# Performance work log

Measured on AMD Instinct MI355X. Metric: run time of the kernel, lower is better.

## Reference

```python
"""Hybrid decoder layer: parallel head groups (multi-scale causal pooling mixer + MoBA block-sparse attention)
sharing one combined input projection and one output projection, followed by 4-head cross-attention into
256 memory tokens and a dense SwiGLU FFN. Post-LayerNorm with DeepNorm residual scaling, NoPE.

Inputs:  x   (BATCH, SEQ, D_MODEL) float32   residual stream
         mem (BATCH, 256, D_MODEL) float32   memory tokens
         per-layer parameters stacked over a leading DEPTH axis.
Output:  (BATCH, SEQ, D_MODEL)
"""
import jax, jax.numpy as jnp
from jax import lax

D_MODEL = 1024
BATCH = 16
SEQ = 4096
DEPTH = 1

MEM_LEN = 256
POOL_WIDTH = D_MODEL // 2
POOL_WINDOWS = (2, 4, 8, 16)
POOL_GROUP = POOL_WIDTH // len(POOL_WINDOWS)
ATTN_WIDTH = D_MODEL - POOL_WIDTH
ATTN_HEAD_DIM = 64
ATTN_HEADS = ATTN_WIDTH // ATTN_HEAD_DIM
IN_WIDTH = POOL_WIDTH + 3 * ATTN_WIDTH
MOBA_BLOCK = 256
MOBA_TOPK = 3
Q_CHUNK = 16
XATTN_HEADS = 4
XATTN_HEAD_DIM = D_MODEL // XATTN_HEADS
D_FF = -(-8 * D_MODEL // (3 * 256)) * 256
DEEPNORM_ALPHA = (2.0 * DEPTH) ** 0.25
DEEPNORM_BETA = (8.0 * DEPTH) ** -0.25
LN_EPS = 1e-5


def layer_norm(x, g, b):
    xf = x.astype(jnp.float32)
    mu = jnp.mean(xf, axis=-1, keepdims=True)
    var = jnp.mean(jnp.square(xf - mu), axis=-1, keepdims=True)
    return ((xf - mu) * lax.rsqrt(var + LN_EPS) * g + b).astype(x.dtype)


def multiscale_pool(u, w_pool, pool_scale):
    """u: (B,S,POOL_WIDTH). Causal trailing-window mean minus token, per-group linear, per-channel scale."""
    B_, S_, _ = u.shape
    uf = u.astype(jnp.float32)
    cs = jnp.pad(jnp.cumsum(uf, axis=1), ((0, 0), (1, 0), (0, 0)))
    t = jnp.arange(S_)
    groups = []
    for g, w in enumerate(POOL_WINDOWS):
        sl = slice(g * POOL_GROUP, (g + 1) * POOL_GROUP)
        c_hi = cs[:, 1:, sl]
        c_lo = jnp.pad(cs[:, :S_ + 1 - w, sl], ((0, 0), (w - 1, 0), (0, 0)))
        count = jnp.minimum(t + 1, w).astype(jnp.float32)[None, :, None]
        groups.append((c_hi - c_lo) / count - uf[..., sl])
    pooled = jnp.stack(groups, axis=2)
    mixed = jnp.einsum('bsgc,gcd->bsgd', pooled, w_pool.astype(jnp.float32))
    return (mixed.reshape(B_, S_, POOL_WIDTH) * pool_scale).astype(u.dtype)


def moba_attention(q, k, v):
    """q,k,v: (B,S,H,Dh). Each query attends to its own block (causal) plus the top-k fully-past
    blocks ranked by q . mean(k over block); selected blocks' keys/values are gathered."""
    B_, S_, H, Dh = q.shape
    nb = -(-S_ // MOBA_BLOCK)
    s_pad = nb * MOBA_BLOCK
    pad = ((0, 0), (0, s_pad - S_), (0, 0), (0, 0))
    q, k, v = [jnp.pad(a, pad).transpose(0, 2, 1, 3) for a in (q, k, v)]
    kb = k.reshape(B_, H, nb, MOBA_BLOCK, Dh)
    vb = v.reshape(B_, H, nb, MOBA_BLOCK, Dh)
    k_mean = jnp.mean(kb.astype(jnp.float32), axis=3)
    topk = min(MOBA_TOPK, nb - 1)
    scale = ATTN_HEAD_DIM ** -0.5
    n_chunks = -(-S_ // Q_CHUNK)
    gather_blocks = jax.vmap(jax.vmap(lambda tab, ix: tab[ix]))

    def chunk_fn(ci):
        q0 = ci * Q_CHUNK
        blk = q0 // MOBA_BLOCK
        qc = lax.dynamic_slice_in_dim(q, q0, Q_CHUNK, axis=2)
        k_own = lax.dynamic_slice_in_dim(k, blk * MOBA_BLOCK, MOBA_BLOCK, axis=2)
        v_own = lax.dynamic_slice_in_dim(v, blk * MOBA_BLOCK, MOBA_BLOCK, axis=2)
        qpos = q0 + jnp.arange(Q_CHUNK)
        kpos = blk * MOBA_BLOCK + jnp.arange(MOBA_BLOCK)
        s_own = jnp.einsum('bhqd,bhkd->bhqk', qc, k_own,
                           preferred_element_type=jnp.float32) * scale
        s_own = jnp.where(kpos[None, :] <= qpos[:, None], s_own, -jnp.inf)
        if topk > 0:
            gate = jnp.einsum('bhqd,bhnd->bhqn', qc.astype(jnp.float32), k_mean)
            gate = jnp.where(jnp.arange(nb) < blk, gate, -jnp.inf)
            _, idx = lax.top_k(gate, topk)
            valid = idx < blk
            k_sel = gather_blocks(kb, idx)
            v_sel = gather_blocks(vb, idx)
            s_sel = jnp.einsum('bhqd,bhqnkd->bhqnk', qc, k_sel,
                               preferred_element_type=jnp.float32) * scale
            s_sel = jnp.where(valid[..., None], s_sel, -jnp.inf)
            s_sel = s_sel.reshape(B_, H, Q_CHUNK, topk * MOBA_BLOCK)
            p = jax.nn.softmax(jnp.concatenate([s_sel, s_own], axis=-1), axis=-1)
            p_sel = p[..., :topk * MOBA_BLOCK].reshape(B_, H, Q_CHUNK, topk, MOBA_BLOCK)
            p_own = p[..., topk * MOBA_BLOCK:]
            o = (jnp.einsum('bhqnk,bhqnkd->bhqd', p_sel.astype(v.dtype), v_sel,
                            preferred_element_type=jnp.float32)
                 + jnp.einsum('bhqk,bhkd->bhqd', p_own.astype(v.dtype), v_own,
                              preferred_element_type=jnp.float32))
        else:
            p_own = jax.nn.softmax(s_own, axis=-1)
            o = jnp.einsum('bhqk,bhkd->bhqd', p_own.astype(v.dtype), v_own,
                           preferred_element_type=jnp.float32)
        return o.astype(q.dtype)

    out = lax.map(chunk_fn, jnp.arange(n_chunks))
    out = out.transpose(1, 0, 3, 2, 4).reshape(B_, n_chunks * Q_CHUNK, H, Dh)
    return out[:, :S_]


def memory_cross_attention(h, mem, w_xq, w_xkv, w_xo):
    B_, S_, D = h.shape
    M = mem.shape[1]
    q = (h @ w_xq).reshape(B_, S_, XATTN_HEADS, XATTN_HEAD_DIM)
    kv = mem @ w_xkv
    k = kv[..., :D].reshape(B_, M, XATTN_HEADS, XATTN_HEAD_DIM)
    v = kv[..., D:].reshape(B_, M, XATTN_HEADS, XATTN_HEAD_DIM)
    s = jnp.einsum('bshd,bmhd->bhsm', q, k,
                   preferred_element_type=jnp.float32) * (XATTN_HEAD_DIM ** -0.5)
    p = jax.nn.softmax(s, axis=-1)
    o = jnp.einsum('bhsm,bmhd->bshd', p.astype(v.dtype), v).reshape(B_, S_, D)
    return o @ w_xo


def swiglu(h, w_gate, w_up, w_down):
    return (jax.nn.silu(h @ w_gate) * (h @ w_up)) @ w_down


def setup_inputs(seed: int = 0) -> dict:
    key = jax.random.key(seed)
    ks = jax.random.split(key, 20)
    f32 = jnp.float32
    nrm = lambda k, shape, s: jax.random.normal(k, shape, f32) * s
    L, D = DEPTH, D_MODEL
    return {
        "x": nrm(ks[0], (BATCH, SEQ, D), 1.0),
        "mem": nrm(ks[1], (BATCH, MEM_LEN, D), 1.0),
        "w_in": nrm(ks[2], (L, D, IN_WIDTH), D ** -0.5),
        "w_pool": nrm(ks[3], (L, len(POOL_WINDOWS), POOL_GROUP, POOL_GROUP), POOL_GROUP ** -0.5),
        "pool_scale": 1.0 + nrm(ks[4], (L, POOL_WIDTH), 0.02),
        "w_out": nrm(ks[5], (L, D, D), D ** -0.5 * DEEPNORM_BETA),
        "ln1_g": 1.0 + nrm(ks[6], (L, D), 0.02),
        "ln1_b": nrm(ks[7], (L, D), 0.02),
        "w_xq": nrm(ks[8], (L, D, D), D ** -0.5),
        "w_xkv": nrm(ks[9], (L, D, 2 * D), D ** -0.5),
        "w_xo": nrm(ks[10], (L, D, D), D ** -0.5 * DEEPNORM_BETA),
        "ln2_g": 1.0 + nrm(ks[11], (L, D), 0.02),
        "ln2_b": nrm(ks[12], (L, D), 0.02),
        "w_gate": nrm(ks[13], (L, D, D_FF), D ** -0.5),
        "w_up": nrm(ks[14], (L, D, D_FF), D ** -0.5),
        "w_down": nrm(ks[15], (L, D_FF, D), D_FF ** -0.5 * DEEPNORM_BETA),
        "ln3_g": 1.0 + nrm(ks[16], (L, D), 0.02),
        "ln3_b": nrm(ks[17], (L, D), 0.02),
    }


def reference(x, mem, w_in, w_pool, pool_scale, w_out, ln1_g, ln1_b, w_xq, w_xkv, w_xo,
              ln2_g, ln2_b, w_gate, w_up, w_down, ln3_g, ln3_b):
    B_, S_, _ = x.shape
    h = x
    for l in range(DEPTH):
        z = h @ w_in[l]
        u = z[..., :POOL_WIDTH]
        q = z[..., POOL_WIDTH:POOL_WIDTH + ATTN_WIDTH].reshape(B_, S_, ATTN_HEADS, ATTN_HEAD_DIM)
        k = z[..., POOL_WIDTH + ATTN_WIDTH:POOL_WIDTH + 2 * ATTN_WIDTH].reshape(B_, S_, ATTN_HEADS, ATTN_HEAD_DIM)
        v = z[..., POOL_WIDTH + 2 * ATTN_WIDTH:].reshape(B_, S_, ATTN_HEADS, ATTN_HEAD_DIM)
        pool_out = multiscale_pool(u, w_pool[l], pool_scale[l])
        attn_out = moba_attention(q, k, v).reshape(B_, S_, ATTN_WIDTH)
        mix = jnp.concatenate([pool_out, attn_out], axis=-1) @ w_out[l]
        h = layer_norm(DEEPNORM_ALPHA * h + mix, ln1_g[l], ln1_b[l])
        h = layer_norm(DEEPNORM_ALPHA * h + memory_cross_attention(h, mem, w_xq[l], w_xkv[l], w_xo[l]),
                       ln2_g[l], ln2_b[l])
        h = layer_norm(DEEPNORM_ALPHA * h + swiglu(h, w_gate[l], w_up[l], w_down[l]),
                       ln3_g[l], ln3_b[l])
    return h
```

## Files before the change

### kernel.hip

```cpp
#include <hip/hip_runtime.h>
#include <hip/hip_cooperative_groups.h>
#include <cstdio>
#include <cstdint>
namespace cg = cooperative_groups;

#ifndef N_LAUNCH_MODE
#define N_LAUNCH_MODE 0
#endif

#define LAS __attribute__((address_space(3)))
typedef unsigned short bf16_t;
typedef short bf16x8 __attribute__((ext_vector_type(8)));
typedef short s16x4 __attribute__((ext_vector_type(4)));
typedef float f32x4 __attribute__((ext_vector_type(4)));
typedef float f32x2 __attribute__((ext_vector_type(2)));
typedef unsigned u32x4 __attribute__((ext_vector_type(4)));
typedef unsigned u32x2 __attribute__((ext_vector_type(2)));

constexpr int BATCH = 16, SEQ = 4096, DM = 1024, TOK = BATCH * SEQ;
constexpr int MEMLEN = 256, MEMROWS = BATCH * MEMLEN;
constexpr int INW = 2048, DFF = 2816, NBLK = SEQ / 256;
constexpr float ALPHA = 1.189207115002721f;
constexpr float LN_EPS = 1e-5f;
constexpr float LOG2E = 1.4426950408889634f;

constexpr size_t MiB = 1u << 20;
constexpr size_t WS_KM = 0;
constexpr size_t WS_CTL = 1 * MiB, CTL_BYTES = 16384;
constexpr size_t WS_WIN = 2 * MiB, WS_WOUT = 6 * MiB, WS_WXQ = 8 * MiB, WS_WXKV = 10 * MiB, WS_WXO = 14 * MiB, WS_WGU = 16 * MiB, WS_WDN = 27 * MiB, WS_WPOOL = 33 * MiB;
constexpr size_t WS_MEMB = 34 * MiB, WS_MEMKV = 42 * MiB;
constexpr size_t WS_XB = 64 * MiB;
constexpr size_t WS_Z = 192 * MiB;
constexpr size_t WS_MIX = 448 * MiB;
constexpr size_t WS_HF = 192 * MiB;
constexpr size_t WS_PST1 = 576 * MiB, WS_PST2 = 584 * MiB;
constexpr size_t WS_CDX = 60 * MiB, WS_CDG = 60 * MiB + 65536;
constexpr size_t WS_CDB = 60 * MiB + 131072;
constexpr size_t WS_BTM = 592 * MiB, WS_BTN = 624 * MiB;
constexpr size_t WS_END = 656 * MiB;

typedef __bf16 bf16x2_t __attribute__((ext_vector_type(2)));
__device__ __forceinline__ unsigned cvt_pk_bf16(float lo, float hi) { f32x2 v = {lo, hi}; bf16x2_t b = __builtin_convertvector(v, bf16x2_t); return __builtin_bit_cast(unsigned, b); }
__device__ __forceinline__ float xmax16(float v) { auto r = __builtin_amdgcn_permlane16_swap(__float_as_uint(v), __float_as_uint(v), false, false); return fmaxf(__uint_as_float(r[0]), __uint_as_float(r[1])); }
__device__ __forceinline__ float xmax32(float v) { auto r = __builtin_amdgcn_permlane32_swap(__float_as_uint(v), __float_as_uint(v), false, false); return fmaxf(__uint_as_float(r[0]), __uint_as_float(r[1])); }
__device__ __forceinline__ float xsum16(float v) { auto r = __builtin_amdgcn_permlane16_swap(__float_as_uint(v), __float_as_uint(v), false, false); return __uint_as_float(r[0]) + __uint_as_float(r[1]); }
__device__ __forceinline__ float xsum32(float v) { auto r = __builtin_amdgcn_permlane32_swap(__float_as_uint(v), __float_as_uint(v), false, false); return __uint_as_float(r[0]) + __uint_as_float(r[1]); }
__device__ __forceinline__ float bf2f(unsigned short b) { return __uint_as_float(((unsigned)b) << 16); }
__device__ __forceinline__ float wave_sum(float v) {
#pragma unroll
    for (int o = 1; o < 64; o <<= 1) v += __shfl_xor(v, o);
    return v;
}

namespace pg8 {
constexpr int BM = 256, BK = 64, HALF = 128, HTB = HALF * BK * 2, STAGE_BYTES = 8 * HTB, NXCD = 8, WGM = 4;
__host__ __device__ __forceinline__ int lds_byte(int r, int c) { const int st = (r >> 4) * 2 + (c >> 5), rr = r & 15, cc = c & 31, ob = rr * 64 + cc * 2; return st * 1024 + (ob ^ (((ob >> 9) & 1) << 5)); }
__host__ __device__ __forceinline__ void stage_rc(int b, int& R, int& C) { const int st = b / 1024, sb = b % 1024, swz = sb ^ (((sb >> 9) & 1) << 5); R = (st >> 1) * 16 + swz / 64; C = (st & 1) * 32 + (swz % 64) / 2; }
__host__ __device__ __forceinline__ int perm32(int rho) { const int n = rho >> 4, i = rho & 15; return 8 * (i >> 2) + 4 * n + (i & 3); }

struct Unit { int pm, pn; };
struct Gemm { const bf16_t* A; const bf16_t* Bt; int M, N, K; int lda = 0, ldb = 0, mode = 0; size_t s1 = 0; };
__device__ __forceinline__ void unit_ptrs(const Gemm& g, const Unit& u, const char*& cA, const char*& cB) {
    const int lda = g.lda ? g.lda : g.K, ldb = g.ldb ? g.ldb : g.K;
    if (g.mode <= 1) { cA = (const char*)g.A + (size_t)u.pm * BM * lda * 2; cB = (const char*)g.Bt + (size_t)u.pn * BM * ldb * 2 + (g.mode == 1 ? (size_t)(u.pm >> 4) * g.s1 : 0); }
    else if (g.mode == 2) { cA = (const char*)g.A + (size_t)(u.pm >> 2) * 256 * lda * 2 + (size_t)(u.pm & 3) * 512; cB = (const char*)g.Bt + (size_t)u.pn * BM * ldb * 2 + (size_t)(u.pm & 3) * 512; }
    else { cA = (const char*)g.A + (size_t)u.pn * BM * lda * 2 + (size_t)(u.pm & 3) * 512; cB = (const char*)g.Bt + (size_t)(u.pm >> 2) * 256 * ldb * 2 + (size_t)(u.pm & 3) * 512; }
}

struct StaticOrder {
    int nM, nN, nwg, G, c, wgm;
    __device__ void init(int M, int N, int G_, int c_, int wgm_ = WGM) { nM = M / BM; nN = N / BM; nwg = nM * nN; G = G_; c = c_; wgm = wgm_; }
    __device__ bool next(int i, Unit& u) const {
        const long L = (long)i * G + c; if (L >= nwg) return false;
        int wgid = (int)L; { const int q = nwg / NXCD, r = nwg % NXCD, xcd = wgid % NXCD, off = wgid / NXCD; wgid = (xcd < r ? xcd * (q + 1) : r * (q + 1) + (xcd - r) * q) + off; }
        const int nig = wgm * nN, gid = wgid / nig, fm = gid * wgm, gsz = (nM - fm) < wgm ? (nM - fm) : wgm;
        u.pm = fm + ((wgid % nig) % gsz); u.pn = (wgid % nig) / gsz; return true;
    }
};

struct EpiBf16 {
    static constexpr bool PERM = true;
    bf16_t* O; int ldc;
    __device__ __forceinline__ void operator()(const f32x4 (&acc)[2][2][4][2], const Unit& u, int wr, int wc, int fr, int fq) const {
        const int row0 = u.pm * BM + wr * 64 + fr; const int col0 = u.pn * BM + wc * 32 + 8 * fq;
#pragma unroll
        for (int ai = 0; ai < 2; ++ai)
#pragma unroll
            for (int m = 0; m < 4; ++m) { bf16_t* rowp = O + (size_t)(row0 + ai * HALF + m * 16) * ldc + col0;
#pragma unroll
                for (int bj = 0; bj < 2; ++bj) { const f32x4 v0 = acc[ai][bj][m][0], v1 = acc[ai][bj][m][1];
                    u32x4 w; w.x = cvt_pk_bf16(v0[0], v0[1]); w.y = cvt_pk_bf16(v0[2], v0[3]); w.z = cvt_pk_bf16(v1[0], v1[1]); w.w = cvt_pk_bf16(v1[2], v1[3]);
                    *(u32x4*)(rowp + bj * HALF) = w; } }
    }
};
__device__ __forceinline__ void row_stats(const float* pst, int row, int fq, float& mu, float& rstd) {
    const f32x4 a = *(const f32x4*)(pst + (size_t)row * 32 + 8 * fq), b = *(const f32x4*)(pst + (size_t)row * 32 + 8 * fq + 4);
    float s1 = (a[0] + a[2]) + (b[0] + b[2]), s2 = (a[1] + a[3]) + (b[1] + b[3]);
    s1 = xsum32(xsum16(s1)); s2 = xsum32(xsum16(s2));
    mu = s1 * (1.0f / 1024.0f); const float var = s2 * (1.0f / 1024.0f) - mu * mu; rstd = 1.0f / sqrtf(var + LN_EPS);
}
template <bool HAS_LN, bool HAS_OUT> struct EpiResStat {
    static constexpr bool PERM = true;
    const bf16_t* R; bf16_t* YB; int ldc; float alpha; const float* st_in; const float* g; const float* b; float* st_out;
    __device__ __forceinline__ void operator()(const f32x4 (&acc)[2][2][4][2], const Unit& u, int wr, int wc, int fr, int fq) const {
        const int row0 = u.pm * BM + wr * 64 + fr; const int col0 = u.pn * BM + wc * 32 + 8 * fq;
        f32x4 gv[2][2], bv[2][2];
        if (HAS_LN) {
#pragma unroll
            for (int bj = 0; bj < 2; ++bj)
#pragma unroll
                for (int n = 0; n < 2; ++n) { gv[bj][n] = *(const f32x4*)(g + col0 + bj * HALF + 4 * n); bv[bj][n] = *(const f32x4*)(b + col0 + bj * HALF + 4 * n); }
        }
#pragma unroll
        for (int ai = 0; ai < 2; ++ai)
#pragma unroll
            for (int m = 0; m < 4; ++m) { const int row = row0 + ai * HALF + m * 16; const size_t off = (size_t)row * ldc + col0;
                float mu = 0.f, rs = 1.f; if (HAS_LN) row_stats(st_in, row, fq, mu, rs);
                float s1 = 0.f, s2 = 0.f;
#pragma unroll
                for (int bj = 0; bj < 2; ++bj) { const u32x4 rr = *(const u32x4*)(R + off + bj * HALF);
                    f32x4 v0 = (f32x4){__uint_as_float(rr.x << 16), __uint_as_float(rr.x & 0xffff0000u), __uint_as_float(rr.y << 16), __uint_as_float(rr.y & 0xffff0000u)};
                    f32x4 v1 = (f32x4){__uint_as_float(rr.z << 16), __uint_as_float(rr.z & 0xffff0000u), __uint_as_float(rr.w << 16), __uint_as_float(rr.w & 0xffff0000u)};
                    if (HAS_LN) { v0 = (v0 - mu) * rs * gv[bj][0] + bv[bj][0]; v1 = (v1 - mu) * rs * gv[bj][1] + bv[bj][1]; }
                    const f32x4 y0 = v0 * alpha + acc[ai][bj][m][0], y1 = v1 * alpha + acc[ai][bj][m][1];
                    u32x4 w; w.x = cvt_pk_bf16(y0[0], y0[1]); w.y = cvt_pk_bf16(y0[2], y0[3]); w.z = cvt_pk_bf16(y1[0], y1[1]); w.w = cvt_pk_bf16(y1[2], y1[3]);
                    *(u32x4*)(YB + off + bj * HALF) = w;
                    s1 += ((y0[0] + y0[1]) + (y0[2] + y0[3])) + ((y1[0] + y1[1]) + (y1[2] + y1[3]));
                    s2 += ((y0[0] * y0[0] + y0[1] * y0[1]) + (y0[2] * y0[2] + y0[3] * y0[3])) + ((y1[0] * y1[0] + y1[1] * y1[1]) + (y1[2] * y1[2] + y1[3] * y1[3])); }
                if (HAS_OUT) { s1 = xsum32(xsum16(s1)); s2 = xsum32(xsum16(s2));
                    if (fq == 0) *(f32x2*)(st_out + (size_t)row * 32 + (u.pn * 4 + wc) * 2) = (f32x2){s1, s2}; } }
    }
};
struct EpiLnBf16 {
    static constexpr bool PERM = true;
    bf16_t* O; int ldc; const float* st_in; const float* cvec; const float* dvec;
    __device__ __forceinline__ void operator()(const f32x4 (&acc)[2][2][4][2], const Unit& u, int wr, int wc, int fr, int fq) const {
        const int row0 = u.pm * BM + wr * 64 + fr; const int col0 = u.pn * BM + wc * 32 + 8 * fq;
        f32x4 cv[2][2], dv[2][2];
#pragma unroll
        for (int bj = 0; bj < 2; ++bj)
#pragma unroll
            for (int n = 0; n < 2; ++n) { cv[bj][n] = *(const f32x4*)(cvec + col0 + bj * HALF + 4 * n); dv[bj][n] = *(const f32x4*)(dvec + col0 + bj * HALF + 4 * n); }
#pragma unroll
        for (int ai = 0; ai < 2; ++ai)
#pragma unroll
            for (int m = 0; m < 4; ++m) { const int row = row0 + ai * HALF + m * 16; bf16_t* rowp = O + (size_t)row * ldc + col0;
                float mu, rs; row_stats(st_in, row, fq, mu, rs);
#pragma unroll
                for (int bj = 0; bj < 2; ++bj) { const f32x4 v0 = (acc[ai][bj][m][0] - cv[bj][0] * mu) * rs + dv[bj][0], v1 = (acc[ai][bj][m][1] - cv[bj][1] * mu) * rs + dv[bj][1];
                    u32x4 w; w.x = cvt_pk_bf16(v0[0], v0[1]); w.y = cvt_pk_bf16(v0[2], v0[3]); w.z = cvt_pk_bf16(v1[0], v1[1]); w.w = cvt_pk_bf16(v1[2], v1[3]);
                    *(u32x4*)(rowp + bj * HALF) = w; } }
    }
};
struct EpiLnSwiGLU {
    static constexpr bool PERM = false;
    bf16_t* O; int ldc; const float* st_in; const float* cvec; const float* dvec;
    __device__ __forceinline__ void operator()(const f32x4 (&acc)[2][2][4][2], const Unit& u, int wr, int wc, int fr, int fq) const {
        const int row0 = u.pm * BM + wr * 64 + fr; const int col0 = u.pn * HALF + wc * 16 + 4 * fq; const int gcol0 = u.pn * BM + wc * 32 + 4 * fq;
        f32x4 cv[2][2], dv[2][2];
#pragma unroll
        for (int bj = 0; bj < 2; ++bj)
#pragma unroll
            for (int n = 0; n < 2; ++n) { cv[bj][n] = *(const f32x4*)(cvec + gcol0 + bj * HALF + 16 * n); dv[bj][n] = *(const f32x4*)(dvec + gcol0 + bj * HALF + 16 * n); }
#pragma unroll
        for (int ai = 0; ai < 2; ++ai)
#pragma unroll
            for (int m = 0; m < 4; ++m) { const int row = row0 + ai * HALF + m * 16; bf16_t* rowp = O + (size_t)row * ldc + col0;
                float mu, rs; row_stats(st_in, row, fq, mu, rs);
#pragma unroll
                for (int bj = 0; bj < 2; ++bj) { const f32x4 g = (acc[ai][bj][m][0] - cv[bj][0] * mu) * rs + dv[bj][0], up = (acc[ai][bj][m][1] - cv[bj][1] * mu) * rs + dv[bj][1]; float h[4];
#pragma unroll
                    for (int j = 0; j < 4; ++j) { const float s = g[j] * __builtin_amdgcn_rcpf(1.0f + __builtin_amdgcn_exp2f(-g[j] * LOG2E)); h[j] = s * up[j]; }
                    u32x2 w; w.x = cvt_pk_bf16(h[0], h[1]); w.y = cvt_pk_bf16(h[2], h[3]);
                    *(u32x2*)(rowp + bj * 64) = w; } }
    }
};

struct EpiPrep {
    static constexpr bool PERM = true;
    bf16_t* O; float scale; int omode;
    __device__ __forceinline__ void operator()(const f32x4 (&acc)[2][2][4][2], const Unit& u, int wr, int wc, int fr, int fq) const {
        bf16_t* base = (omode == 0) ? O + (size_t)u.pm * 256 * 1024 + u.pn * 256 : O + (size_t)(u.pm >> 2) * 1048576 + (size_t)u.pn * 256 * 1024 + (u.pm & 3) * 256;
        base += (size_t)(wr * 64 + fr) * 1024 + wc * 32 + 8 * fq;
#pragma unroll
        for (int ai = 0; ai < 2; ++ai)
#pragma unroll
            for (int m = 0; m < 4; ++m) { bf16_t* rowp = base + (size_t)(ai * HALF + m * 16) * 1024;
#pragma unroll
                for (int bj = 0; bj < 2; ++bj) { const f32x4 v0 = acc[ai][bj][m][0] * scale, v1 = acc[ai][bj][m][1] * scale;
                    u32x4 w; w.x = cvt_pk_bf16(v0[0], v0[1]); w.y = cvt_pk_bf16(v0[2], v0[3]); w.z = cvt_pk_bf16(v1[0], v1[1]); w.w = cvt_pk_bf16(v1[2], v1[3]);
                    *(u32x4*)(rowp + bj * HALF) = w; } }
    }
};
struct EpiSoftmaxP {
    static constexpr bool PERM = true;
    bf16_t* P; const float* st_in; const float* cb; const float* db; LAS float* xb;
    __device__ __forceinline__ void operator()(f32x4 (&acc)[2][2][4][2], const Unit& u, int wr, int wc, int fr, int fq) const {
        const int rl0 = wr * 64 + fr; const int col0 = u.pn * BM + wc * 32 + 8 * fq; const int bt = u.pm >> 4;
        {
            f32x4 cv[2][2], dv[2][2];
#pragma unroll
            for (int bj = 0; bj < 2; ++bj)
#pragma unroll
                for (int n = 0; n < 2; ++n) { cv[bj][n] = *(const f32x4*)(cb + bt * 1024 + col0 + bj * HALF + 4 * n); dv[bj][n] = *(const f32x4*)(db + bt * 1024 + col0 + bj * HALF + 4 * n); }
#pragma unroll
            for (int ai = 0; ai < 2; ++ai)
#pragma unroll
                for (int m = 0; m < 4; ++m) { const int rl = rl0 + ai * HALF + m * 16;
                    float mu, rs; row_stats(st_in, u.pm * BM + rl, fq, mu, rs);
                    float mx = -INFINITY;
#pragma unroll
                    for (int bj = 0; bj < 2; ++bj)
#pragma unroll
                        for (int n = 0; n < 2; ++n) { const f32x4 s = (acc[ai][bj][m][n] - cv[bj][n] * mu) * rs + dv[bj][n]; acc[ai][bj][m][n] = s;
                            mx = fmaxf(fmaxf(mx, s[0]), fmaxf(s[1], fmaxf(s[2], s[3]))); }
                    mx = xmax32(xmax16(mx));
                    if (fq == 0) xb[rl * 4 + wc] = mx; }
        }
        asm volatile("s_waitcnt lgkmcnt(0)" ::: "memory"); __builtin_amdgcn_s_barrier(); asm volatile("" ::: "memory");
#pragma unroll
        for (int ai = 0; ai < 2; ++ai)
#pragma unroll
            for (int m = 0; m < 4; ++m) { const int rl = rl0 + ai * HALF + m * 16;
                const f32x4 mm = *(const LAS f32x4*)(xb + rl * 4); const float rmax = fmaxf(fmaxf(mm[0], mm[1]), fmaxf(mm[2], mm[3])) * LOG2E;
                float sm = 0.f;
#pragma unroll
                for (int bj = 0; bj < 2; ++bj)
#pragma unroll
                    for (int n = 0; n < 2; ++n) { f32x4 p;
#pragma unroll
                        for (int j = 0; j < 4; ++j) p[j] = __builtin_amdgcn_exp2f(__builtin_fmaf(acc[ai][bj][m][n][j], LOG2E, -rmax));
                        acc[ai][bj][m][n] = p; sm += (p[0] + p[1]) + (p[2] + p[3]); }
                sm = xsum32(xsum16(sm));
                if (fq == 0) xb[1024 + rl * 4 + wc] = sm; }
        asm volatile("s_waitcnt lgkmcnt(0)" ::: "memory"); __builtin_amdgcn_s_barrier(); asm volatile("" ::: "memory");
#pragma unroll
        for (int ai = 0; ai < 2; ++ai)
#pragma unroll
            for (int m = 0; m < 4; ++m) { const int rl = rl0 + ai * HALF + m * 16;
                const f32x4 ss = *(const LAS f32x4*)(xb + 1024 + rl * 4); const float inv = 1.0f / ((ss[0] + ss[1]) + (ss[2] + ss[3]));
                bf16_t* rowp = P + (size_t)(u.pm * BM + rl) * 1024 + col0;
#pragma unroll
                for (int bj = 0; bj < 2; ++bj) { const f32x4 v0 = acc[ai][bj][m][0] * inv, v1 = acc[ai][bj][m][1] * inv;
                    u32x4 w; w.x = cvt_pk_bf16(v0[0], v0[1]); w.y = cvt_pk_bf16(v0[2], v0[3]); w.z = cvt_pk_bf16(v1[0], v1[1]); w.w = cvt_pk_bf16(v1[2], v1[3]);
                    *(u32x4*)(rowp + bj * HALF) = w; } }
// ... 544 lines not shown
    for (int q = 0; q < 4; ++q) {
        f32x4 v[4]; float s = 0.f;
#pragma unroll
        for (int j = 0; j < 2; ++j) { const u32x4 w = rr[q][j];
            v[2 * j] = (f32x4){__uint_as_float(w.x << 16), __uint_as_float(w.x & 0xffff0000u), __uint_as_float(w.y << 16), __uint_as_float(w.y & 0xffff0000u)};
            v[2 * j + 1] = (f32x4){__uint_as_float(w.z << 16), __uint_as_float(w.z & 0xffff0000u), __uint_as_float(w.w << 16), __uint_as_float(w.w & 0xffff0000u)}; }
#pragma unroll
        for (int c4 = 0; c4 < 4; ++c4) s += (v[c4][0] + v[c4][1]) + (v[c4][2] + v[c4][3]);
        const float mean = wave_sum(s) * (1.f / DM); float s2 = 0.f;
#pragma unroll
        for (int c4 = 0; c4 < 4; ++c4) { v[c4] = v[c4] - mean; s2 += (v[c4][0] * v[c4][0] + v[c4][1] * v[c4][1]) + (v[c4][2] * v[c4][2] + v[c4][3] * v[c4][3]); }
        const float rstd = 1.f / sqrtf(wave_sum(s2) * (1.f / DM) + LN_EPS);
#pragma unroll
        for (int c4 = 0; c4 < 4; ++c4) { const int ci = 512 * (c4 >> 1) + 8 * lane + 4 * (c4 & 1); *(f32x4*)(o + (size_t)q * ld + ci) = v[c4] * rstd * gg[c4] + bb[c4]; }
    }
}

#define XB_TMO      128
#define XB_XCNT(j)  (256  + 64 * (j))
#define XB_XSUB(j)  (1280 + 64 * (j))
#define XB_XGEN(j)  (2304 + 64 * (j))
#define XB_TOP      3328
#define XB_TOPGEN   3392
#define XCD_BAR_WORDS 3456
#define XB_SPIN_CAP (1u << 20)
__device__ __forceinline__ unsigned xb_ld(unsigned* p)              { return __hip_atomic_load(p, __ATOMIC_RELAXED, __HIP_MEMORY_SCOPE_AGENT); }
__device__ __forceinline__ unsigned xb_add(unsigned* p, unsigned v) { return __hip_atomic_fetch_add(p, v, __ATOMIC_RELAXED, __HIP_MEMORY_SCOPE_AGENT); }
__device__ __forceinline__ unsigned xb_xcc_id() { return (unsigned)__builtin_amdgcn_s_getreg((3 << 11) | 20) & 0xFu; }
#define XB_SPIN(cond, bar) do { unsigned _sp = 0; while (cond) { __builtin_amdgcn_s_sleep(1); \
    if ((++_sp & 255u) == 0u) { if (xb_ld(&(bar)[XB_TMO])) break; if (_sp > XB_SPIN_CAP) { atomicAdd(&(bar)[XB_TMO], 1u); break; } } } } while (0)
struct XcdBarrier { unsigned* bar; unsigned x; volatile LAS unsigned* st; };
__device__ __forceinline__ XcdBarrier xcd_barrier_post(unsigned* bar, volatile LAS unsigned* st) {
    XcdBarrier b; b.bar = bar; b.x = xb_xcc_id(); b.st = st;
    if (threadIdx.x == 0) (void)xb_add(&bar[XB_XCNT(b.x)], 1u);
    return b;
}
__device__ __forceinline__ void xcd_barrier_complete(unsigned* bar, unsigned x, unsigned& nloc, unsigned& nx) {
    const unsigned G = gridDim.x * gridDim.y * gridDim.z;
    unsigned sum, cnt, mine, sp = 0u;
    for (;;) {
        sum = 0u; cnt = 0u; mine = 0u;
#pragma unroll
        for (unsigned j = 0; j < 16; ++j) { const unsigned c = xb_ld(&bar[XB_XCNT(j)]); sum += c; cnt += (c > 0u) ? 1u : 0u; mine = (j == x) ? c : mine; }
        if (sum == G) break;
        __builtin_amdgcn_s_sleep(1);
        if ((++sp & 255u) == 0u) { if (xb_ld(&bar[XB_TMO])) break; if (sp > XB_SPIN_CAP) { atomicAdd(&bar[XB_TMO], 1u); break; } }
    }
    nloc = mine > 0u ? mine : 1u; nx = cnt > 0u ? cnt : 1u;
}
__device__ __forceinline__ void xcd_barrier(const XcdBarrier& b) {
    asm volatile("s_waitcnt vmcnt(0)" ::: "memory");
    __syncthreads();
    if (threadIdx.x == 0) {
        unsigned* bar = b.bar;
        __builtin_amdgcn_s_waitcnt(0);
        unsigned nloc = b.st[0], nx = b.st[1];
        if (nloc == 0u) { xcd_barrier_complete(bar, b.x, nloc, nx); b.st[0] = nloc; b.st[1] = nx; }
        const unsigned old = xb_add(&bar[XB_XSUB(b.x)], 1u);
        const unsigned gen = old / nloc;
        if (old + 1u == (gen + 1u) * nloc) {
            __builtin_amdgcn_fence(__ATOMIC_RELEASE, "agent");
            asm volatile("s_waitcnt vmcnt(0)" ::: "memory");
            const unsigned og = xb_add(&bar[XB_TOP], 1u);
            const unsigned tg = og / nx;
            if (og + 1u == (tg + 1u) * nx) xb_add(&bar[XB_TOPGEN], 1u);
            else XB_SPIN(xb_ld(&bar[XB_TOPGEN]) == tg, bar);
            __builtin_amdgcn_fence(__ATOMIC_ACQUIRE, "agent");
            xb_add(&bar[XB_XGEN(b.x)], 1u);
            asm volatile("s_waitcnt vmcnt(0)" ::: "memory");
        } else {
            XB_SPIN(xb_ld(&bar[XB_XGEN(b.x)]) == gen, bar);
            __builtin_amdgcn_fence(__ATOMIC_ACQUIRE, "agent");
            asm volatile("s_waitcnt vmcnt(0)" ::: "memory");
        }
    }
    __syncthreads();
}

#ifndef PROBE_PHASE
#define PROBE_PHASE -1
#endif
constexpr int LDS_BYTES = 159744;
constexpr int LDS_MISC = 159744 - 256;
struct Args { const float* in[18]; float* out; unsigned char* ws; int ph_lo, ph_hi; };
enum { I_X = 0, I_MEM, I_WIN, I_WPOOL, I_PSCALE, I_WOUT, I_LN1G, I_LN1B, I_WXQ, I_WXKV, I_WXO, I_LN2G, I_LN2B, I_WGATE, I_WUP, I_WDOWN, I_LN3G, I_LN3B };
constexpr int N_PHASES = 13;

struct Ctx {
    const float* const* in; LAS unsigned char* lds; unsigned char* ws; float* H;
    int tid, lane, wave, G, bx, vcu, gw, NGW;
};
#define WSP(T, off) ((T*)(c.ws + (off)))

template <int PH> __device__ __forceinline__ void run_phase(const Ctx& c) {
    const int lane = c.lane, wave = c.wave, G = c.G, bx = c.bx, vcu = c.vcu, gw = c.gw, NGW = c.NGW, tid = c.tid;
    LAS unsigned char* lds = c.lds;
    float* KM = WSP(float, WS_KM);
    bf16_t* Win_t = WSP(bf16_t, WS_WIN); bf16_t* Wout_t = WSP(bf16_t, WS_WOUT); bf16_t* Wxq_t = WSP(bf16_t, WS_WXQ); bf16_t* Wxkv_t = WSP(bf16_t, WS_WXKV);
    bf16_t* Wxo_t = WSP(bf16_t, WS_WXO); bf16_t* Wgu_t = WSP(bf16_t, WS_WGU); bf16_t* Wdn_t = WSP(bf16_t, WS_WDN); bf16_t* Wpool_t = WSP(bf16_t, WS_WPOOL);
    bf16_t* MEMB = WSP(bf16_t, WS_MEMB); bf16_t* MEMKV = WSP(bf16_t, WS_MEMKV);
    bf16_t* XB = WSP(bf16_t, WS_XB); bf16_t* Z = WSP(bf16_t, WS_Z); bf16_t* MIX = WSP(bf16_t, WS_MIX); bf16_t* HF = WSP(bf16_t, WS_HF);
    bf16_t* XQ = MIX; bf16_t* XO = Z;
    float* H = c.H; float* PST1 = WSP(float, WS_PST1); float* PST2 = WSP(float, WS_PST2);
    if constexpr (PH == 0) {
        if (bx < 208) {
            const float* W; int N, n0, mode; const float* gg; const float* bb; float* cd; int cdn;
            if (bx < 32) { W = c.in[I_WXQ]; N = DM; n0 = 32 * bx; mode = 0; gg = c.in[I_LN1G]; bb = c.in[I_LN1B]; cd = WSP(float, WS_CDX); cdn = DM; }
            else if (bx < 120) { W = c.in[I_WGATE]; N = DFF; n0 = 32 * (bx - 32); mode = 1; gg = c.in[I_LN2G]; bb = c.in[I_LN2B]; cd = WSP(float, WS_CDG); cdn = 2 * DFF; }
            else { W = c.in[I_WUP]; N = DFF; n0 = 32 * (bx - 120); mode = 2; gg = c.in[I_LN2G]; bb = c.in[I_LN2B]; cd = WSP(float, WS_CDG); cdn = 2 * DFF; }
            const int col = n0 + (lane & 31), kbeg = wave * 128 + (lane >> 5) * 64;
            float cs = 0.f, ds = 0.f;
#pragma unroll 8
            for (int k = kbeg; k < kbeg + 64; ++k) { const float wv = W[(size_t)k * N + col]; cs += gg[k] * wv; ds += bb[k] * wv; }
            cs += __shfl_xor(cs, 32); ds += __shfl_xor(ds, 32);
            LAS float* red = (LAS float*)(lds + 131072);
            if (lane < 32) { red[(wave * 32 + lane) * 2] = cs; red[(wave * 32 + lane) * 2 + 1] = ds; }
            __syncthreads();
            if (tid < 32) { float ct = 0.f, dt = 0.f;
#pragma unroll
                for (int w8 = 0; w8 < 8; ++w8) { ct += red[(w8 * 32 + tid) * 2]; dt += red[(w8 * 32 + tid) * 2 + 1]; }
                const int oi = (mode == 0) ? col : (32 * (col >> 4) + (col & 15) + (mode == 2 ? 16 : 0));
                cd[oi] = ct; cd[cdn + oi] = dt; }
        }
        LAS float* scr = (LAS float*)(lds + wave * 16384);
        constexpr int I_IN = (DM / 64) * (INW / 32), I_SQ = (DM / 64) * (DM / 32), I_KV = (DM / 64) * (2048 / 32), I_GU = (DM / 64) * (DFF / 32), I_DN = (DFF / 64) * (DM / 32), I_PL = 2 * 4;
        constexpr int NITEMS = I_IN + 3 * I_SQ + I_KV + 2 * I_GU + I_DN + 4 * I_PL;
        for (int it = gw; it < NITEMS; it += NGW) {
            int r = it;
            if (r < I_IN) { p0_transpose_item(c.in[I_WIN], DM, INW, Win_t, 0, scr, r, lane); continue; } r -= I_IN;
            if (r < I_SQ) { if (r >= 8 * (DM / 32)) p0_transpose_item(c.in[I_WOUT], DM, DM, Wout_t, 0, scr, r, lane); continue; } r -= I_SQ;
            if (r < I_SQ) { continue; } r -= I_SQ;
            if (r < I_SQ) { p0_transpose_item(c.in[I_WXO], DM, DM, Wxo_t, 0, scr, r, lane); continue; } r -= I_SQ;
            if (r < I_KV) { p0_transpose_item(c.in[I_WXKV], DM, 2048, Wxkv_t, 0, scr, r, lane); continue; } r -= I_KV;
            if (r < I_GU) { p0_transpose_item(c.in[I_WGATE], DM, DFF, Wgu_t, 1, scr, r, lane, c.in[I_LN2G]); continue; } r -= I_GU;
            if (r < I_GU) { p0_transpose_item(c.in[I_WUP], DM, DFF, Wgu_t, 2, scr, r, lane, c.in[I_LN2G]); continue; } r -= I_GU;
            if (r < I_DN) { p0_transpose_item(c.in[I_WDOWN], DFF, DM, Wdn_t, 0, scr, r, lane); continue; } r -= I_DN;
            { const int gidx = r / I_PL; p0_transpose_item(c.in[I_WPOOL] + gidx * 16384, 128, 128, Wpool_t + gidx * 16384, 0, scr, r % I_PL, lane); }
        }
        const size_t gtid = (size_t)vcu * 512 + tid, nthr = (size_t)G * 512;
        for (size_t idx = gtid; idx < (size_t)512 * DM; idx += nthr) {
            const int n = (int)(idx & (DM - 1)), k = (int)(idx >> 10), gidx = k >> 7;
            const float* wp = c.in[I_WPOOL] + (size_t)k * 128;
            const float* ps = c.in[I_PSCALE] + gidx * 128;
            const float* wo = c.in[I_WOUT] + (size_t)(gidx * 128) * DM + n;
            float a = 0.f;
#pragma unroll 8
            for (int d = 0; d < 128; ++d) a += wp[d] * ps[d] * wo[(size_t)d * DM];
            const unsigned pk = cvt_pk_bf16(a, 0.f);
            Wout_t[(size_t)n * DM + k] = (bf16_t)(pk & 0xffffu);
        }
        for (size_t i8 = gtid; i8 < (size_t)DM * DM / 8; i8 += nthr) {
            const float gsc = c.in[I_LN1G][(i8 * 8) >> 10]; const f32x4 a = *(const f32x4*)(c.in[I_WXQ] + i8 * 8) * gsc, b4 = *(const f32x4*)(c.in[I_WXQ] + i8 * 8 + 4) * gsc;
            u32x4 o; o.x = cvt_pk_bf16(a[0], a[1]); o.y = cvt_pk_bf16(a[2], a[3]); o.z = cvt_pk_bf16(b4[0], b4[1]); o.w = cvt_pk_bf16(b4[2], b4[3]); *(u32x4*)(Wxq_t + i8 * 8) = o; }
        cvt_rows_bf16(c.in[I_X], XB, (size_t)TOK * DM / 8, gtid, nthr);
        cvt_rows_bf16(c.in[I_MEM], MEMB, (size_t)MEMROWS * DM / 8, gtid, nthr);
    }
    if constexpr (PH == 1) {
        { pg8::Gemm g{XB, Win_t, TOK, INW, DM}; pg8::StaticOrder S; S.init(TOK, INW, G, bx, 2); pg8::EpiBf16 E{Z, INW}; pg8::gemm_phase(lds, g, S, E); }
        { pg8::Gemm g{MEMB, Wxkv_t, MEMROWS, 2048, DM}; pg8::StaticOrder S; S.init(MEMROWS, 2048, G, bx); pg8::EpiBf16 E{MEMKV, 2048}; pg8::gemm_phase(lds, g, S, E); }
    }
    if constexpr (PH == 2) {
        for (int u = gw; u < BATCH * 8 * NBLK; u += NGW) {
            const int blk = u & 15, h = (u >> 4) & 7, b = u >> 7;
            const bf16_t* kp = Z + ((size_t)b * SEQ + 256 * blk + (lane >> 3)) * INW + 1024 + h * 64 + (lane & 7) * 8;
            float a[8] = {0.f, 0.f, 0.f, 0.f, 0.f, 0.f, 0.f, 0.f};
#pragma unroll 1
            for (int it = 0; it < 32; it += 8) { bf16x8 kv[8];
#pragma unroll
                for (int q = 0; q < 8; ++q) kv[q] = *(const bf16x8*)(kp + (size_t)(it + q) * 8 * INW);
#pragma unroll
                for (int q = 0; q < 8; ++q)
#pragma unroll
                    for (int e = 0; e < 8; ++e) a[e] += bf2f((unsigned short)kv[q][e]); }
#pragma unroll
            for (int e = 0; e < 8; ++e) { a[e] += __shfl_xor(a[e], 8); a[e] += __shfl_xor(a[e], 16); a[e] += __shfl_xor(a[e], 32); }
            if (lane < 8) { float* o = KM + (size_t)u * 64 + lane * 8;
#pragma unroll
                for (int e = 0; e < 8; ++e) o[e] = a[e] * (1.0f / 256.0f); }
        }
        for (int run = gw; run < TOK / 32; run += NGW) {
            const int wdw = 2 << (lane >> 4);
            const size_t t0 = (size_t)run * 32; const int tpos0 = (int)(t0 & (SEQ - 1));
            const bf16_t* up = Z + t0 * INW + lane * 8;
            bf16_t* op = MIX + t0 * DM + lane * 8;
            float sacc[8] = {0.f, 0.f, 0.f, 0.f, 0.f, 0.f, 0.f, 0.f};
#pragma unroll 1
            for (int ib = 1; ib <= 16; ib += 8) { bf16x8 ui[8]; bool ok[8];
#pragma unroll
                for (int q = 0; q < 8; ++q) { const int i = ib + q; ok[q] = (i <= wdw && tpos0 - i >= 0); ui[q] = *(const bf16x8*)(up - (size_t)(ok[q] ? i : 0) * INW); }
#pragma unroll
                for (int q = 0; q < 8; ++q) if (ok[q]) {
#pragma unroll
                    for (int e8 = 0; e8 < 8; ++e8) sacc[e8] += bf2f((unsigned short)ui[q][e8]); } }
#pragma unroll 1
            for (int tb = 0; tb < 32; tb += 8) {
                bf16x8 un[8], uo[8];
#pragma unroll
                for (int i = 0; i < 8; ++i) { un[i] = *(const bf16x8*)(up + (size_t)(tb + i) * INW);
                    const int told = tpos0 + tb + i - wdw; uo[i] = *(const bf16x8*)(up + (size_t)(tb + i - (told >= 0 ? wdw : 0)) * INW); }
#pragma unroll
                for (int i = 0; i < 8; ++i) { const int tpos = tpos0 + tb + i; const bool sub = tpos - wdw >= 0;
                    const float rc = 1.0f / (float)((tpos + 1 < wdw) ? tpos + 1 : wdw); float p[8];
#pragma unroll
                    for (int e8 = 0; e8 < 8; ++e8) { const float uv = bf2f((unsigned short)un[i][e8]); sacc[e8] += uv; if (sub) sacc[e8] -= bf2f((unsigned short)uo[i][e8]); p[e8] = sacc[e8] * rc - uv; }
                    u32x4 pw; pw.x = cvt_pk_bf16(p[0], p[1]); pw.y = cvt_pk_bf16(p[2], p[3]); pw.z = cvt_pk_bf16(p[4], p[5]); pw.w = cvt_pk_bf16(p[6], p[7]);
                    *(u32x4*)(op + (size_t)(tb + i) * DM) = pw; }
            }
        }
    }
    if constexpr (PH == 2) {
        bf16_t* BtM = WSP(bf16_t, WS_BTM); bf16_t* BtN = WSP(bf16_t, WS_BTN); float* CB = WSP(float, WS_CDB); float* DB = CB + 16 * 1024;
        { pg8::Gemm g{MEMKV, Wxq_t, 64 * 256, 1024, 256, 2048, 1024, 2}; pg8::StaticOrder S; S.init(64 * 256, 1024, G, bx); pg8::EpiPrep E{BtM, 0.0625f, 0}; pg8::gemm_phase(lds, g, S, E); }
        { pg8::Gemm g{Wxo_t, MEMKV + 1024, 64 * 256, 1024, 256, 1024, 2048, 3}; pg8::StaticOrder S; S.init(64 * 256, 1024, G, bx); pg8::EpiPrep E{BtN, 1.0f, 1}; pg8::gemm_phase(lds, g, S, E); }
        const float* cx = WSP(float, WS_CDX); const float* dx = cx + DM;
        for (int o8 = vcu * 512 + tid; o8 < 16 * 1024 * 8; o8 += G * 512) {
            const int o = o8 >> 3, part = o8 & 7;
            const int bt = o >> 10, hm = o & 1023, hh = hm >> 8, mm = hm & 255;
            const bf16_t* kr = MEMKV + (size_t)(bt * 256 + mm) * 2048 + hh * 256; float ca = 0.f, da = 0.f;
#pragma unroll
            for (int it = 0; it < 4; ++it) { const int d8 = part + 8 * it; const bf16x8 kv = *(const bf16x8*)(kr + d8 * 8);
                const f32x4 c0 = *(const f32x4*)(cx + hh * 256 + d8 * 8), c1 = *(const f32x4*)(cx + hh * 256 + d8 * 8 + 4), d0 = *(const f32x4*)(dx + hh * 256 + d8 * 8), d1 = *(const f32x4*)(dx + hh * 256 + d8 * 8 + 4);
#pragma unroll
                for (int e8 = 0; e8 < 8; ++e8) { const float kf = bf2f((unsigned short)kv[e8]); ca += (e8 < 4 ? c0[e8 & 3] : c1[e8 & 3]) * kf; da += (e8 < 4 ? d0[e8 & 3] : d1[e8 & 3]) * kf; } }
            ca += __shfl_xor(ca, 1); ca += __shfl_xor(ca, 2); ca += __shfl_xor(ca, 4); da += __shfl_xor(da, 1); da += __shfl_xor(da, 2); da += __shfl_xor(da, 4);
            if (part == 0) { CB[o] = ca * 0.0625f; DB[o] = da * 0.0625f; }
        }
    }
    if constexpr (PH == 3) {
        for (int it = 0; it * G < BATCH * 8 * NBLK; ++it) {
            const int u = it * G + vcu; if (u >= BATCH * 8 * NBLK) break;
            int bh = u >> 4, blk = u & 15;
            if (G == 256) { bh = it * 16 + (vcu >> 4); blk = ((vcu & 15) + 2 * it) & 15; }
            moba_unit(bh >> 3, bh & 7, blk, Z, KM, MIX, lds);
        }
    }
    if constexpr (PH == 4) { pg8::Gemm g{MIX, Wout_t, TOK, DM, DM}; pg8::StaticOrder S; S.init(TOK, DM, G, bx); pg8::EpiResStat<false, true> E{XB, XB, DM, ALPHA, nullptr, nullptr, nullptr, PST1}; pg8::gemm_phase(lds, g, S, E); }
    if constexpr (PH == 5) { }
    if constexpr (PH == 6) { pg8::Gemm g{XB, WSP(bf16_t, WS_BTM), TOK, DM, DM, 0, 0, 1, (size_t)DM * DM * 2}; pg8::StaticOrder S; S.init(TOK, DM, G, bx); pg8::EpiSoftmaxP E{XQ, PST1, WSP(float, WS_CDB), WSP(float, WS_CDB) + 16 * 1024, (LAS float*)(lds + 131072)}; pg8::gemm_phase(lds, g, S, E); }
    if constexpr (PH == 7) { for (int u = vcu; u < (TOK / 128) * 4; u += G) xattn_unit(u >> 2, u & 3, XQ, MEMKV, XO, lds); }
    if constexpr (PH == 8) { pg8::Gemm g{XQ, WSP(bf16_t, WS_BTN), TOK, DM, DM, 0, 0, 1, (size_t)DM * DM * 2}; pg8::StaticOrder S; S.init(TOK, DM, G, bx); pg8::EpiResStat<true, true> E{XB, XB, DM, ALPHA, PST1, c.in[I_LN1G], c.in[I_LN1B], PST2}; pg8::gemm_phase(lds, g, S, E); }
    if constexpr (PH == 9) { }
    if constexpr (PH == 10) { pg8::Gemm g{XB, Wgu_t, TOK, 2 * DFF, DM}; pg8::StaticOrder S; S.init(TOK, 2 * DFF, G, bx); pg8::EpiLnSwiGLU E{HF, DFF, PST2, WSP(float, WS_CDG), WSP(float, WS_CDG) + 2 * DFF}; pg8::gemm_phase(lds, g, S, E); }
    if constexpr (PH == 11) { pg8::Gemm g{HF, Wdn_t, TOK, DM, DFF}; pg8::StaticOrder S; S.init(TOK, DM, G, bx); pg8::EpiResStat<true, false> E{XB, XB, DM, ALPHA, PST2, c.in[I_LN2G], c.in[I_LN2B], nullptr}; pg8::gemm_phase(lds, g, S, E); }
    if constexpr (PH == 12) { for (int r = gw * 4; r < TOK; r += NGW * 4) ln_rows4_bf16in(XB + (size_t)r * DM, c.in[I_LN3G], c.in[I_LN3B], H + (size_t)r * DM, DM, lane); }
}

__global__ void __launch_bounds__(512, 2) fwd_kernel(Args args) {
    extern __shared__ __attribute__((aligned(16))) unsigned char lds_raw[];
    Ctx c;
    c.in = args.in; c.lds = (LAS unsigned char*)lds_raw; c.ws = args.ws; c.H = args.out;
    c.tid = threadIdx.x; c.lane = c.tid & 63; c.wave = __builtin_amdgcn_readfirstlane(c.tid >> 6);
    c.G = gridDim.x; c.bx = blockIdx.x;
    c.vcu = (c.G % 8 == 0) ? (c.bx % 8) * (c.G / 8) + c.bx / 8 : c.bx;
    c.gw = c.vcu * 8 + c.wave; c.NGW = c.G * 8;
    const int lo = args.ph_lo, hi = args.ph_hi;
    volatile LAS unsigned* MISC = (volatile LAS unsigned*)(c.lds + LDS_MISC);
    if (c.tid < 2) MISC[c.tid] = 0u;
    __syncthreads();
    XcdBarrier bar; bar.bar = (unsigned*)(args.ws + WS_CTL); bar.x = 0; bar.st = MISC;
    if (hi - lo > 1) bar = xcd_barrier_post((unsigned*)(args.ws + WS_CTL), MISC);
    if (hi < 0) cg::this_grid().sync();
#define IN(k) (lo <= (k) && (k) < hi)
#define PHASE(k) do { if (IN(k)) { run_phase<k>(c); if (PROBE_PHASE == (k)) { xcd_barrier(bar); run_phase<k>(c); } } \
        if (IN(k) && IN((k) + 1)) { xcd_barrier(bar); } } while (0)
    PHASE(0); PHASE(1); PHASE(2); PHASE(3); PHASE(4); PHASE(6); PHASE(8); PHASE(10); PHASE(11); PHASE(12);
#undef IN
#undef PHASE
}

extern "C" void kernel_launch(void* const* d_in, const int* in_sizes, int n_in, void* d_out, int out_size, void* d_ws, size_t ws_size, hipStream_t stream) {
    static int grid = 0;
    if (grid == 0) {
        if (n_in != 18 || out_size != TOK * DM || ws_size < WS_END) { fprintf(stderr, "kernel_launch: unexpected shapes (n_in %d, out %d, ws %zu)\n", n_in, out_size, ws_size); grid = -1; return; }
        int dev = 0, cus = 0, per_cu = 0;
        (void)hipGetDevice(&dev); (void)hipDeviceGetAttribute(&cus, hipDeviceAttributeMultiprocessorCount, dev);
        if (hipFuncSetAttribute((const void*)fwd_kernel, hipFuncAttributeMaxDynamicSharedMemorySize, LDS_BYTES) != hipSuccess) { fprintf(stderr, "kernel_launch: hipFuncSetAttribute failed\n"); grid = -1; return; }
        if (hipOccupancyMaxActiveBlocksPerMultiprocessor(&per_cu, (const void*)fwd_kernel, 512, LDS_BYTES) != hipSuccess || per_cu < 1) { fprintf(stderr, "kernel_launch: occupancy query says %d\n", per_cu); per_cu = 1; }
        (void)hipGetLastError();
        grid = cus * 1;
        if (grid <= 0) grid = 256;
    }
    if (grid < 0) return;
    Args a{};
    for (int i = 0; i < 18; ++i) a.in[i] = (const float*)d_in[i];
    a.out = (float*)d_out; a.ws = (unsigned char*)d_ws;
#if N_LAUNCH_MODE == 1
    for (int p = 0; p < N_PHASES; ++p) { a.ph_lo = p; a.ph_hi = p + 1; hipLaunchKernelGGL(fwd_kernel, dim3(grid), dim3(512), LDS_BYTES, stream, a); }
#else
    a.ph_lo = 0; a.ph_hi = N_PHASES;
    (void)hipMemsetAsync((unsigned char*)d_ws + WS_CTL, 0, CTL_BYTES, stream);
    void* kargs[] = {&a};
    hipError_t e = hipLaunchCooperativeKernel((const void*)fwd_kernel, dim3(grid), dim3(512), kargs, LDS_BYTES, stream);
    if (e != hipSuccess) fprintf(stderr, "kernel_launch: cooperative launch failed: %s (grid %d)\n", hipGetErrorString(e), grid);
#endif
}
```

Baseline: 2.487 ms.

## Fuse MoBA key-block mean into input-projection GEMM epilogue via atomics

Moves the per-block key-mean computation out of a separate phase-2 pass that re-read K from the Z buffer. The in-projection GEMM epilogue now column-reduces the fp32 accumulators for the K tiles and atomically adds the scaled partial sums into KM, which is zeroed in phase 0. This removes a global read of the K slice but adds shuffles and atomics to the epilogue, and sums fp32 values before bf16 rounding. It also drops the per-call WGM override of 2 for this GEMM, so the tile ordering falls back to the default group size.

Result: no change. 2.468 ms (-0.8%).

```diff
diff --git a/kernel.hip b/kernel.hip
--- a/kernel.hip
+++ b/kernel.hip
@@ -68,19 +68,19 @@
 }
 
 struct StaticOrder {
-    int nM, nN, nwg, G, c, wgm;
-    __device__ void init(int M, int N, int G_, int c_, int wgm_ = WGM) { nM = M / BM; nN = N / BM; nwg = nM * nN; G = G_; c = c_; wgm = wgm_; }
+    int nM, nN, nwg, G, c;
+    __device__ void init(int M, int N, int G_, int c_) { nM = M / BM; nN = N / BM; nwg = nM * nN; G = G_; c = c_; }
     __device__ bool next(int i, Unit& u) const {
         const long L = (long)i * G + c; if (L >= nwg) return false;
         int wgid = (int)L; { const int q = nwg / NXCD, r = nwg % NXCD, xcd = wgid % NXCD, off = wgid / NXCD; wgid = (xcd < r ? xcd * (q + 1) : r * (q + 1) + (xcd - r) * q) + off; }
-        const int nig = wgm * nN, gid = wgid / nig, fm = gid * wgm, gsz = (nM - fm) < wgm ? (nM - fm) : wgm;
+        const int nig = WGM * nN, gid = wgid / nig, fm = gid * WGM, gsz = (nM - fm) < WGM ? (nM - fm) : WGM;
         u.pm = fm + ((wgid % nig) % gsz); u.pn = (wgid % nig) / gsz; return true;
     }
 };
 
 struct EpiBf16 {
     static constexpr bool PERM = true;
-    bf16_t* O; int ldc;
+    bf16_t* O; int ldc; float* km = nullptr;
     __device__ __forceinline__ void operator()(const f32x4 (&acc)[2][2][4][2], const Unit& u, int wr, int wc, int fr, int fq) const {
         const int row0 = u.pm * BM + wr * 64 + fr; const int col0 = u.pn * BM + wc * 32 + 8 * fq;
 #pragma unroll
@@ -91,6 +91,20 @@
                 for (int bj = 0; bj < 2; ++bj) { const f32x4 v0 = acc[ai][bj][m][0], v1 = acc[ai][bj][m][1];
                     u32x4 w; w.x = cvt_pk_bf16(v0[0], v0[1]); w.y = cvt_pk_bf16(v0[2], v0[3]); w.z = cvt_pk_bf16(v1[0], v1[1]); w.w = cvt_pk_bf16(v1[2], v1[3]);
                     *(u32x4*)(rowp + bj * HALF) = w; } }
+        if (km && (u.pn == 4 || u.pn == 5)) {
+#pragma unroll
+            for (int bj = 0; bj < 2; ++bj)
+#pragma unroll
+                for (int n = 0; n < 2; ++n) { f32x4 cs = (f32x4){0.f, 0.f, 0.f, 0.f};
+#pragma unroll
+                    for (int ai = 0; ai < 2; ++ai)
+#pragma unroll
+                        for (int m = 0; m < 4; ++m) cs = cs + acc[ai][bj][m][n];
+#pragma unroll
+                    for (int j = 0; j < 4; ++j) { float v = cs[j]; v += __shfl_xor(v, 1); v += __shfl_xor(v, 2); v += __shfl_xor(v, 4); v += __shfl_xor(v, 8);
+                        if (fr == 0) { const int kc = (u.pn - 4) * 256 + bj * HALF + wc * 32 + 8 * fq + 4 * n + j;
+                            __hip_atomic_fetch_add(km + (size_t)(((u.pm >> 4) * 8 + (kc >> 6)) * 16 + (u.pm & 15)) * 64 + (kc & 63), v * (1.0f / 256.0f), __ATOMIC_RELAXED, __HIP_MEMORY_SCOPE_AGENT); } } }
+        }
     }
 };
 __device__ __forceinline__ void row_stats(const float* pst, int row, int fq, float& mu, float& rstd) {
@@ -941,32 +955,15 @@
         for (size_t i8 = gtid; i8 < (size_t)DM * DM / 8; i8 += nthr) {
             const float gsc = c.in[I_LN1G][(i8 * 8) >> 10]; const f32x4 a = *(const f32x4*)(c.in[I_WXQ] + i8 * 8) * gsc, b4 = *(const f32x4*)(c.in[I_WXQ] + i8 * 8 + 4) * gsc;
             u32x4 o; o.x = cvt_pk_bf16(a[0], a[1]); o.y = cvt_pk_bf16(a[2], a[3]); o.z = cvt_pk_bf16(b4[0], b4[1]); o.w = cvt_pk_bf16(b4[2], b4[3]); *(u32x4*)(Wxq_t + i8 * 8) = o; }
+        for (size_t i4 = gtid; i4 < (size_t)BATCH * 8 * NBLK * 64 / 4; i4 += nthr) *((f32x4*)KM + i4) = (f32x4){0.f, 0.f, 0.f, 0.f};
         cvt_rows_bf16(c.in[I_X], XB, (size_t)TOK * DM / 8, gtid, nthr);
         cvt_rows_bf16(c.in[I_MEM], MEMB, (size_t)MEMROWS * DM / 8, gtid, nthr);
     }
     if constexpr (PH == 1) {
-        { pg8::Gemm g{XB, Win_t, TOK, INW, DM}; pg8::StaticOrder S; S.init(TOK, INW, G, bx, 2); pg8::EpiBf16 E{Z, INW}; pg8::gemm_phase(lds, g, S, E); }
+        { pg8::Gemm g{XB, Win_t, TOK, INW, DM}; pg8::StaticOrder S; S.init(TOK, INW, G, bx); pg8::EpiBf16 E{Z, INW, KM}; pg8::gemm_phase(lds, g, S, E); }
         { pg8::Gemm g{MEMB, Wxkv_t, MEMROWS, 2048, DM}; pg8::StaticOrder S; S.init(MEMROWS, 2048, G, bx); pg8::EpiBf16 E{MEMKV, 2048}; pg8::gemm_phase(lds, g, S, E); }
     }
     if constexpr (PH == 2) {
-        for (int u = gw; u < BATCH * 8 * NBLK; u += NGW) {
-            const int blk = u & 15, h = (u >> 4) & 7, b = u >> 7;
-            const bf16_t* kp = Z + ((size_t)b * SEQ + 256 * blk + (lane >> 3)) * INW + 1024 + h * 64 + (lane & 7) * 8;
-            float a[8] = {0.f, 0.f, 0.f, 0.f, 0.f, 0.f, 0.f, 0.f};
-#pragma unroll 1
-            for (int it = 0; it < 32; it += 8) { bf16x8 kv[8];
-#pragma unroll
-                for (int q = 0; q < 8; ++q) kv[q] = *(const bf16x8*)(kp + (size_t)(it + q) * 8 * INW);
-#pragma unroll
-                for (int q = 0; q < 8; ++q)
-#pragma unroll
-                    for (int e = 0; e < 8; ++e) a[e] += bf2f((unsigned short)kv[q][e]); }
-#pragma unroll
-            for (int e = 0; e < 8; ++e) { a[e] += __shfl_xor(a[e], 8); a[e] += __shfl_xor(a[e], 16); a[e] += __shfl_xor(a[e], 32); }
-            if (lane < 8) { float* o = KM + (size_t)u * 64 + lane * 8;
-#pragma unroll
-                for (int e = 0; e < 8; ++e) o[e] = a[e] * (1.0f / 256.0f); }
-        }
         for (int run = gw; run < TOK / 32; run += NGW) {
             const int wdw = 2 << (lane >> 4);
             const size_t t0 = (size_t)run * 32; const int tpos0 = (int)(t0 & (SEQ - 1));
```
